# Performance work log

Measured on AMD Instinct MI355X. Metric: run time of the kernel, lower is better.

The kernel has to match this reference:

```python
"""Hybrid bidirectional encoder trunk, DEPTH layers, applied with one shared parameter set to two request batches.

Inputs:  x_prompt (BATCH, SEQ, D_MODEL), x_sample (DEC_BATCH, DEC_SEQ, D_MODEL), then the weights.
Outputs: (y_prompt (BATCH, SEQ, D_MODEL), y_sample (DEC_BATCH, DEC_SEQ, D_MODEL)).

Every layer: half-step SwiGLU FFN -> token mixing -> half-step SwiGLU FFN (macaron), each sub-layer
wrapped in sandwich RMSNorm (pre-norm and post-norm; the post-norm output is added to the residual).
Even layers: one combined input projection feeding two parallel head groups:
  A = chunked gMLP spatial gating (chunks of 128 positions, full 128x128 mixing matrix per head group),
  B = Conformer convolution module (GLU -> centred depthwise conv width 31 -> LayerNorm -> swish);
  outputs concatenated into one output projection.
Odd layers: C = FNet mixing, real part of the 2-D DFT over (positions, channels of each of 4 channel groups)
  of the normalised input, followed by a linear map.
"""
import jax, jax.numpy as jnp
from jax import lax

D_MODEL = 1024
BATCH = 1
SEQ = 16384
DEPTH = 2
DEC_BATCH = 16
DEC_SEQ = 2048

D_MIX = D_MODEL
D_A = D_MIX // 2
D_B = D_MIX - D_A
CHUNK = 128
A_HEADS = 4
A_HEAD_DIM = D_A // A_HEADS
CONV_WIDTH = 31
CONV_PAD = CONV_WIDTH // 2
C_GROUPS = 4
D_FF = ((8 * D_MODEL // 3 + 255) // 256) * 256
N_EVEN = (DEPTH + 1) // 2
EPS = 1e-6


def rms_norm(x, g):
    xf = x.astype(jnp.float32)
    y = xf * lax.rsqrt(jnp.mean(xf * xf, axis=-1, keepdims=True) + EPS)
    return (y * g.astype(jnp.float32)).astype(x.dtype)


def layer_norm(x, g, b):
    xf = x.astype(jnp.float32)
    mu = jnp.mean(xf, axis=-1, keepdims=True)
    xc = xf - mu
    var = jnp.mean(xc * xc, axis=-1, keepdims=True)
    y = xc * lax.rsqrt(var + EPS) * g.astype(jnp.float32) + b.astype(jnp.float32)
    return y.astype(x.dtype)


def swiglu(x, w_gate, w_up, w_down):
    return (jax.nn.silu(x @ w_gate) * (x @ w_up)) @ w_down


def mixer_ab(h, w_in, sg_ln_g, sg_ln_b, sg_w, sg_b, conv_w, conv_b, conv_ln_g, conv_ln_b, w_out):
    bsz, s, _ = h.shape
    proj = h @ w_in
    z = jax.nn.gelu(proj[..., :2 * D_A])
    u, v = z[..., :D_A], z[..., D_A:]
    v = layer_norm(v, sg_ln_g, sg_ln_b)
    v = v.reshape(bsz, s // CHUNK, CHUNK, A_HEADS, A_HEAD_DIM)
    sv = jnp.einsum('hqp,bnphc->bnqhc', sg_w, v) + sg_b.T[None, None, :, :, None]
    a_out = u * sv.reshape(bsz, s, D_A)
    g_in = proj[..., 2 * D_A:]
    c = g_in[..., :D_B] * jax.nn.sigmoid(g_in[..., D_B:])
    c = lax.conv_general_dilated(
        c, conv_w[:, None, :].astype(c.dtype), window_strides=(1,),
        padding=[(CONV_PAD, CONV_PAD)], dimension_numbers=('NWC', 'WIO', 'NWC'),
        feature_group_count=D_B) + conv_b
    c = jax.nn.silu(layer_norm(c, conv_ln_g, conv_ln_b))
    return jnp.concatenate([a_out, c], axis=-1) @ w_out


def mixer_c(h, w_out):
    bsz, s, d = h.shape
    hf = h.astype(jnp.float32).reshape(bsz, s, C_GROUPS, d // C_GROUPS)
    f = jnp.fft.fftn(hf, axes=(1, 3), norm='ortho').real.astype(h.dtype).reshape(bsz, s, d)
    return f @ w_out


def half_ffn(x, pre_g, w_gate, w_up, w_down, post_g):
    return x + 0.5 * rms_norm(swiglu(rms_norm(x, pre_g), w_gate, w_up, w_down), post_g)


def trunk(x, ffn_pre_g, ffn_w_gate, ffn_w_up, ffn_w_down, ffn_post_g,
          mix_pre_g, mix_w_out, mix_post_g, ab_w_in, sg_ln_g, sg_ln_b, sg_w, sg_b,
          conv_w, conv_b, conv_ln_g, conv_ln_b):
    for i in range(DEPTH):
        x = half_ffn(x, ffn_pre_g[i, 0], ffn_w_gate[i, 0], ffn_w_up[i, 0], ffn_w_down[i, 0], ffn_post_g[i, 0])
        h = rms_norm(x, mix_pre_g[i])
        if i % 2 == 0:
            e = i // 2
            m = mixer_ab(h, ab_w_in[e], sg_ln_g[e], sg_ln_b[e], sg_w[e], sg_b[e],
                         conv_w[e], conv_b[e], conv_ln_g[e], conv_ln_b[e], mix_w_out[i])
        else:
            m = mixer_c(h, mix_w_out[i])
        x = x + rms_norm(m, mix_post_g[i])
        x = half_ffn(x, ffn_pre_g[i, 1], ffn_w_gate[i, 1], ffn_w_up[i, 1], ffn_w_down[i, 1], ffn_post_g[i, 1])
    return x


def setup_inputs(seed: int = 0) -> dict:
    key = jax.random.key(seed)
    ks = jax.random.split(key, 19)
    f32 = jnp.float32

    def nrm(k, shape, scale):
        return jax.random.normal(k, shape, f32) * scale

    def gain(k, shape):
        return 1.0 + 0.02 * jax.random.normal(k, shape, f32)

    return {
        "x_prompt": nrm(ks[0], (BATCH, SEQ, D_MODEL), 1.0),
        "x_sample": nrm(ks[1], (DEC_BATCH, DEC_SEQ, D_MODEL), 1.0),
        "ffn_pre_g": gain(ks[2], (DEPTH, 2, D_MODEL)),
        "ffn_w_gate": nrm(ks[3], (DEPTH, 2, D_MODEL, D_FF), D_MODEL ** -0.5),
        "ffn_w_up": nrm(ks[4], (DEPTH, 2, D_MODEL, D_FF), D_MODEL ** -0.5),
        "ffn_w_down": nrm(ks[5], (DEPTH, 2, D_FF, D_MODEL), D_FF ** -0.5),
        "ffn_post_g": gain(ks[6], (DEPTH, 2, D_MODEL)),
        "mix_pre_g": gain(ks[7], (DEPTH, D_MODEL)),
        "mix_w_out": nrm(ks[8], (DEPTH, D_MIX, D_MODEL), D_MIX ** -0.5),
        "mix_post_g": gain(ks[9], (DEPTH, D_MODEL)),
        "ab_w_in": nrm(ks[10], (N_EVEN, D_MODEL, 2 * D_A + 2 * D_B), D_MODEL ** -0.5),
        "sg_ln_g": gain(ks[11], (N_EVEN, D_A)),
        "sg_ln_b": nrm(ks[12], (N_EVEN, D_A), 0.02),
        "sg_w": nrm(ks[13], (N_EVEN, A_HEADS, CHUNK, CHUNK), CHUNK ** -0.5),
        "sg_b": gain(ks[14], (N_EVEN, A_HEADS, CHUNK)),
        "conv_w": nrm(ks[15], (N_EVEN, CONV_WIDTH, D_B), CONV_WIDTH ** -0.5),
        "conv_b": nrm(ks[16], (N_EVEN, D_B), 0.02),
        "conv_ln_g": gain(ks[17], (N_EVEN, D_B)),
        "conv_ln_b": nrm(ks[18], (N_EVEN, D_B), 0.02),
    }


def reference(x_prompt, x_sample, ffn_pre_g, ffn_w_gate, ffn_w_up, ffn_w_down, ffn_post_g,
              mix_pre_g, mix_w_out, mix_post_g, ab_w_in, sg_ln_g, sg_ln_b, sg_w, sg_b,
              conv_w, conv_b, conv_ln_g, conv_ln_b):
    params = (ffn_pre_g, ffn_w_gate, ffn_w_up, ffn_w_down, ffn_post_g,
              mix_pre_g, mix_w_out, mix_post_g, ab_w_in, sg_ln_g, sg_ln_b, sg_w, sg_b,
              conv_w, conv_b, conv_ln_g, conv_ln_b)
    y_prompt = trunk(x_prompt, *params)
    y_sample = trunk(x_sample, *params)
    return (y_prompt, y_sample)
```

## Files before the change

### kernel.hip

```cpp
#include <hip/hip_runtime.h>
#include <hip/hip_bf16.h>
#include <hip/hip_cooperative_groups.h>
#include <cstdio>
namespace cg = cooperative_groups;

typedef unsigned short u16;
typedef unsigned int u32;
typedef __attribute__((ext_vector_type(8))) short bf16x8;
typedef __attribute__((ext_vector_type(16))) float f32x16;
typedef __attribute__((ext_vector_type(4))) float f32x4;
#define DEVI __device__ __forceinline__

#ifndef REP_BIG
#define REP_BIG 1
#endif
#ifndef REP_SMALL
#define REP_SMALL 1
#endif
#ifndef REP_BAR
#define REP_BAR 1
#endif
constexpr int T = 49152;
constexpr int TP = 16384;
constexpr int D = 1024;
// ... 351 lines not shown
  typedef PreRows Pre;
  DEVI Pre prefetch(const Unit& u, int wr, int fr) const {
    Pre q;
#pragma unroll
    for (int ai = 0; ai < 2; ++ai)
#pragma unroll
      for (int m = 0; m < 4; ++m) q.s[ai][m] = stat[u.pm * BM + wr * 64 + fr + ai * HALF + m * 16];
    return q;
  }
  DEVI void operator()(const f32x4 (&acc)[2][2][4][2], const Unit& u, int wr, int wc, int fr, int fq, const Pre& pre) const {
    const int row0 = u.pm * BM + wr * 64 + fr, col0 = u.pn * 128 + wc * 32 + 8 * fq;
#pragma unroll
    for (int ai = 0; ai < 2; ++ai)
#pragma unroll
      for (int m = 0; m < 4; ++m) {
        const int row = row0 + ai * HALF + m * 16;
        const float r = rsqrtf(pre.s[ai][m] * (1.f / 1024.f) + EPS);
        const float rn = -1.4426950408889634f * r, rr = r * r;
        f32x4 o0, o1;
#pragma unroll
        for (int j = 0; j < 4; ++j) {
          const float g0 = acc[ai][0][m][0][j], g1 = acc[ai][0][m][1][j];
          o0[j] = (g0 * acc[ai][1][m][0][j]) * (rr * __builtin_amdgcn_rcpf(1.f + __builtin_amdgcn_exp2f(g0 * rn)));
          o1[j] = (g1 * acc[ai][1][m][1][j]) * (rr * __builtin_amdgcn_rcpf(1.f + __builtin_amdgcn_exp2f(g1 * rn)));
        }
        u32x4 w; w.x = pack2(o0[0], o0[1]); w.y = pack2(o0[2], o0[3]); w.z = pack2(o1[0], o1[1]); w.w = pack2(o1[2], o1[3]);
        __builtin_nontemporal_store(w, (u32x4*)(act + (size_t)row * FF + col0));
      }
  }
};
struct EpiStore {
  static constexpr bool PERM = true;
  u16* O; int ldc; int gelu_pn; const float* stat;
  typedef PreRows Pre;
  DEVI Pre prefetch(const Unit& u, int wr, int fr) const {
    Pre q;
#pragma unroll
    for (int ai = 0; ai < 2; ++ai)
#pragma unroll
      for (int m = 0; m < 4; ++m) q.s[ai][m] = stat ? stat[u.pm * BM + wr * 64 + fr + ai * HALF + m * 16] : 0.f;
    return q;
  }
  DEVI void operator()(const f32x4 (&acc)[2][2][4][2], const Unit& u, int wr, int wc, int fr, int fq, const Pre& pre) const {
    const int row0 = u.pm * BM + wr * 64 + fr, col0 = u.pn * BM + wc * 32 + 8 * fq;
    const bool ge = u.pn < gelu_pn;
#pragma unroll
    for (int ai = 0; ai < 2; ++ai)
#pragma unroll
      for (int m = 0; m < 4; ++m) {
        const int row = row0 + ai * HALF + m * 16;
        const float r = stat ? rsqrtf(pre.s[ai][m] * (1.f / 1024.f) + EPS) : 1.f;
        u16* rowp = O + (size_t)row * ldc + col0;
#pragma unroll
        for (int bj = 0; bj < 2; ++bj) {
          f32x4 v0 = acc[ai][bj][m][0] * r, v1 = acc[ai][bj][m][1] * r;
          if (ge) {
#pragma unroll
            for (int j = 0; j < 4; ++j) { v0[j] = geluf_(v0[j]); v1[j] = geluf_(v1[j]); }
          }
          u32x4 w; w.x = pack2(v0[0], v0[1]); w.y = pack2(v0[2], v0[3]); w.z = pack2(v1[0], v1[1]); w.w = pack2(v1[2], v1[3]);
          *(u32x4*)(rowp + bj * HALF) = w;
        }
      }
  }
};
template <bool SAMPLE>
struct AddrF1 {
  const char *A, *H; unsigned rowA, rowB; size_t hA, hB;
  DEVI AddrF1(const u16* T1, const u16* H_) : A((const char*)T1), H((const char*)H_), rowA(512), rowB((SAMPLE ? 16 : 128) * 2048), hA((size_t)128 * 512), hB(2048) {}
  DEVI const char* a(const Unit& u) const { const int g = SAMPLE ? (u.pn >> 7) : (u.pn >> 6); return A + (size_t)g * 512 * 512 + (size_t)u.pm * 256 * 512; }
  DEVI const char* b(const Unit& u) const {
    if (SAMPLE) { const int g = u.pn >> 7, bb = (u.pn >> 3) & 15, pair = u.pn & 7; return H + ((size_t)(TP + bb * 2048 + 2 * pair) * 1024 + g * 256) * 2; }
    const int g = u.pn >> 6, pair = u.pn & 63; return H + ((size_t)(2 * pair) * 1024 + g * 256) * 2;
  }
};
template <bool SAMPLE>
struct EpiF1 {
  static constexpr bool PERM = false;
  u16* Zt;
  typedef PreNone Pre;
  DEVI Pre prefetch(const Unit&, int, int) const { return Pre{}; }
  DEVI void operator()(const f32x4 (&acc)[2][2][4][2], const Unit& u, int wr, int wc, int fr, int fq, const Pre&) const {
    const int s = u.pm;
    const int g = SAMPLE ? (u.pn >> 7) : (u.pn >> 6);
    const int bb = (u.pn >> 3) & 15;
    const int pair = SAMPLE ? (u.pn & 7) : (u.pn & 63);
#pragma unroll
    for (int ai = 0; ai < 2; ++ai)
#pragma unroll
      for (int m = 0; m < 4; ++m) {
        const int cp = g * 256 + 128 * ai + 64 * wr + 16 * m + fr;
#pragma unroll
        for (int bj = 0; bj < 2; ++bj) {
          const int n2 = 2 * pair + bj;
          const long rowz = SAMPLE ? (((long)cp * 16 + bb) * 16 + n2) : ((long)cp * 128 + n2);
          u16* dst = Zt + (rowz * 2 + s) * 128 + 32 * wc + 4 * fq;
#pragma unroll
          for (int n = 0; n < 2; ++n) {
            const f32x4 v = acc[ai][bj][m][n];
            uint2 o; o.x = pack2(v[0], v[1]); o.y = pack2(v[2], v[3]);
            *(uint2*)(dst + 16 * n) = o;
          }
        }
      }
  }
};
template <bool SAMPLE>
struct EpiFA {
  static constexpr bool PERM = false;
  u16* Yt;
  typedef PreNone Pre;
  DEVI Pre prefetch(const Unit&, int, int) const { return Pre{}; }
  DEVI void operator()(const f32x4 (&acc)[2][2][4][2], const Unit& u, int wr, int wc, int fr, int fq, const Pre&) const {
    constexpr float W = SAMPLE ? (6.283185307179586f / 2048.f) : (6.283185307179586f / 16384.f);
#pragma unroll
    for (int m = 0; m < 4; ++m) {
      int k1 = 64 * wr + 16 * m + fr;
      asm volatile("" : "+v"(k1));
#pragma unroll
      for (int n = 0; n < 2; ++n) {
        const int n2 = SAMPLE ? 4 * fq : (32 * wc + 16 * n + 4 * fq);
        float ct[4], st[4];
#pragma unroll
        for (int j = 0; j < 4; ++j) {
          const float ang = (float)((n2 + j) * k1) * W;
          ct[j] = __cosf(ang);
          st[j] = __sinf(ang);
        }
#pragma unroll
        for (int bj = 0; bj < 2; ++bj) {
          unsigned off;
          if (SAMPLE) off = ((unsigned)((8 * bj + 2 * wc + n) * 128 + k1) * 1024u + (unsigned)u.pn) * 32u + (unsigned)n2;
          else off = (unsigned)k1 * 262144u + (unsigned)(2 * u.pn + bj) * 256u + (unsigned)n2;
          const f32x4 re = acc[0][bj][m][n], im = acc[1][bj][m][n];
          uint2 o;
          o.x = pack2(re[0] * ct[0] + im[0] * st[0], re[1] * ct[1] + im[1] * st[1]);
          o.y = pack2(re[2] * ct[2] + im[2] * st[2], re[3] * ct[3] + im[3] * st[3]);
          *(uint2*)(Yt + off) = o;
          o.x = pack2(im[0] * ct[0] - re[0] * st[0], im[1] * ct[1] - re[1] * st[1]);
          o.y = pack2(im[2] * ct[2] - re[2] * st[2], im[3] * ct[3] - re[3] * st[3]);
          *(uint2*)(Yt + off + (SAMPLE ? 16 : 128)) = o;
        }
        __builtin_amdgcn_sched_barrier(0);
      }
    }
  }
};
}

template <bool SAMPLE>
DEVI void phase_f1_pg8(const int TIDX, const Params& p, LAS unsigned char* ldsl) {
  pg8::Gemm g{nullptr, nullptr, 512, SAMPLE ? 131072 : 65536, 256};
  pg8::AddrF1<SAMPLE> ad((const u16*)(p.ws + WS_T1), (const u16*)(p.ws + WS_H));
  pg8::EpiF1<SAMPLE> E{(u16*)(p.ws + WS_BIG) + (SAMPLE ? (size_t)262144 * 256 : 0)};
  pg8::gemm_phase_ad(TIDX, ldsl, g, ad, E);
}
template <bool SAMPLE>
DEVI void phase_fa_pg8(const int TIDX, const Params& p, LAS unsigned char* ldsl) {
  pg8::Gemm g{(const u16*)(p.ws + WS_T2), (const u16*)(p.ws + WS_BIG) + (SAMPLE ? (size_t)262144 * 256 : 0), 256, SAMPLE ? 262144 : 131072, 256};
  pg8::EpiFA<SAMPLE> E{(u16*)(p.ws + WS_BIG) + (SAMPLE ? (size_t)0 : (size_t)131072 * 256)};
  pg8::gemm_phase(TIDX, ldsl, g, E);
}


DEVI void phase_g1(const int TIDX, const Params& p, int f, LAS unsigned char* ldsl) {
  pg8::Gemm g{(const u16*)(p.ws + WS_XB), (const u16*)(p.ws + WS_WGU) + (size_t)(f & 1) * 5632 * 1024, T, 5632, 1024};
  pg8::EpiSwiglu E{(u16*)(p.ws + WS_BIG), (const float*)(p.ws + WS_STAT)};
  pg8::gemm_phase(TIDX, ldsl, g, E);
}
DEVI void phase_g2(const int TIDX, const Params& p, int f, LAS unsigned char* ldsl) {
  pg8::Gemm g{(const u16*)(p.ws + WS_BIG), (const u16*)(p.ws + WS_WD) + (size_t)(f & 1) * 1024 * 2816, T, 1024, FF};
  pg8::EpiStore E{(u16*)(p.ws + WS_H), 1024, 0, nullptr};
  pg8::gemm_phase(TIDX, ldsl, g, E);
}
DEVI void phase_gin(const int TIDX, const Params& p, LAS unsigned char* ldsl) {
  pg8::Gemm g{(const u16*)(p.ws + WS_XB), (const u16*)(p.ws + WS_WIN), T, 2048, 1024};
  pg8::EpiStore E{(u16*)(p.ws + WS_BIG), 2048, 4, (const float*)(p.ws + WS_STAT)};
  pg8::gemm_phase(TIDX, ldsl, g, E);
}
DEVI void phase_gout(const int TIDX, const Params& p, int layer, LAS unsigned char* ldsl) {
  pg8::Gemm g{(const u16*)(p.ws + WS_H), (const u16*)(p.ws + WS_WOUT) + (size_t)layer * 1024 * 1024, T, 1024, 1024};
  pg8::EpiStore E{(u16*)(p.ws + WS_BIG), 1024, 0, nullptr};
  pg8::gemm_phase(TIDX, ldsl, g, E);
}

DEVI void phase_sgu(const int TIDX, const Params& p, u16* lds) {
  const int SB = TIDX >> 8, TID = TIDX & 255;
  lds += SB * 32768;
  const u16* vt = (const u16*)(p.ws + WS_BIG) + (size_t)T * 2048;
  const u16* sgw = (const u16*)(p.ws + WS_SGW);
  const u16* proj = (const u16*)(p.ws + WS_BIG);
  u16* cat = (u16*)(p.ws + WS_H);
  const int ntiles = 768;
  const int lane = TID & 63, wave = TID >> 6, wm = wave >> 1, wn = wave & 1;
  for (int t = 2 * blockIdx.x + SB; t < ntiles; t += 2 * gridDim.x) {
    int mt, nt;
    tile_map(t, 1, mt, nt);
    const int head = mt / 192;
    f32x16 acc[4][2];
    const long arow0 = (long)mt * 256;
    gemm_mainloop(TID, vt, [=](int r) { return (arow0 + r) * 128; }, sgw + head * 128 * 128, 128, 128, lds, acc);
#pragma unroll
    for (int nb = 0; nb < 2; ++nb) {
      const int q = wn * 64 + nb * 32 + (lane & 31);
      const float bias = p.sg_b[head * 128 + q];
#pragma unroll
      for (int mb = 0; mb < 4; ++mb)
#pragma unroll
        for (int rg = 0; rg < 4; ++rg) {
          int rh = (mt % 192) * 256 + wm * 128 + mb * 32 + rg * 8 + (lane >> 5) * 4;
          int chunk = rh >> 7, c = rh & 127;
          long token = (long)chunk * 128 + q;
          uint2 uv = *(const uint2*)(proj + token * 2048 + head * 128 + c);
          float o0 = (acc[mb][nb][rg * 4 + 0] + bias) * bf_lo(uv.x);
          float o1 = (acc[mb][nb][rg * 4 + 1] + bias) * bf_hi(uv.x);
          float o2 = (acc[mb][nb][rg * 4 + 2] + bias) * bf_lo(uv.y);
          float o3 = (acc[mb][nb][rg * 4 + 3] + bias) * bf_hi(uv.y);
          uint2 ov;
          ov.x = pack2(o0, o1);
          ov.y = pack2(o2, o3);
          *(uint2*)(cat + token * 1024 + head * 128 + c) = ov;
        }
    }
  }
}

template <bool SAMPLE>
DEVI void phase_f1(const int TIDX, const Params& p, u16* lds) {
  const int SB = TIDX >> 8, TID = TIDX & 255;
  lds += SB * 32768;
  const u16* H = (const u16*)(p.ws + WS_H);
  const u16* T1 = (const u16*)(p.ws + WS_T1);
  u16* Zt = (u16*)(p.ws + WS_BIG);
  const int NT = 16, MT = SAMPLE ? 128 : 64, ntiles = MT * NT;
  const int lane = TID & 63, wave = TID >> 6, wm = wave >> 1, wn = wave & 1;
  for (int t = 2 * blockIdx.x + SB; t < ntiles; t += 2 * gridDim.x) {
    int mt, nt;
    tile_map(t, NT, mt, nt);
    const int g = nt >> 2, nq = nt & 3;
    f32x16 acc[4][2];
    if (SAMPLE) {
      const long tb = TP + (long)(mt >> 3) * 2048 + 2 * (mt & 7);
      gemm_mainloop(TID, H, [=](int r) { return (tb + (long)(r & 127) * 16 + (r >> 7)) * 1024 + g * 256; },
                    T1 + (size_t)nq * 128 * 256, 256, 256, lds, acc);
    } else {
      const long tb = 2 * mt;
      gemm_mainloop(TID, H, [=](int r) { return (tb + (long)(r & 127) * 128 + (r >> 7)) * 1024 + g * 256; },
                    T1 + (size_t)nq * 128 * 256, 256, 256, lds, acc);
    }
    const int s = nq >> 1;
#pragma unroll
    for (int nb = 0; nb < 2; ++nb) {
      const int cp = g * 256 + (nq & 1) * 128 + wn * 64 + nb * 32 + (lane & 31);
      long rowz;
      if (SAMPLE) rowz = ((long)cp * 16 + (mt >> 3)) * 16 + 2 * (mt & 7) + wm;
      else rowz = (long)cp * 128 + 2 * mt + wm;
      u16* dst = Zt + (rowz * 2 + s) * 128;
#pragma unroll
      for (int mb = 0; mb < 4; ++mb)
#pragma unroll
        for (int rg = 0; rg < 4; ++rg) {
          int n1 = mb * 32 + rg * 8 + (lane >> 5) * 4;
          uint2 ov;
          ov.x = pack2(acc[mb][nb][rg * 4 + 0], acc[mb][nb][rg * 4 + 1]);
          ov.y = pack2(acc[mb][nb][rg * 4 + 2], acc[mb][nb][rg * 4 + 3]);
          *(uint2*)(dst + n1) = ov;
        }
    }
  }
}

template <bool SAMPLE>
DEVI void phase_fa(const int TIDX, const Params& p, u16* lds) {
  const int SB = TIDX >> 8, TID = TIDX & 255;
  lds += SB * 32768;
  const u16* Zt = (const u16*)(p.ws + WS_BIG);
  const u16* T2 = (const u16*)(p.ws + WS_T2);
  u16* Yt = (u16*)(p.ws + WS_BIG) + (SAMPLE ? (size_t)262144 * 256 : (size_t)131072 * 256);
  const int NT = 2, MT = SAMPLE ? 1024 : 512, ntiles = MT * NT;
  const int lane = TID & 63, wave = TID >> 6, wm = wave >> 1, wn = wave & 1;
  for (int t = 2 * blockIdx.x + SB; t < ntiles; t += 2 * gridDim.x) {
    int mt, nt;
    tile_map(t, NT, mt, nt);
    f32x16 acc[4][2];
    const long arow0 = (long)mt * 256;
    gemm_mainloop(TID, Zt, [=](int r) { return (arow0 + r) * 256; }, T2 + (size_t)nt * 128 * 256, 256, 256, lds, acc);
    const int k1 = 32 * (nt * 2 + wn) + (lane & 31);
#pragma unroll
    for (int mb = 0; mb < 4; ++mb)
#pragma unroll
      for (int rg = 0; rg < 4; ++rg) {
        const long row = arow0 + wm * 128 + mb * 32 + rg * 8 + (lane >> 5) * 4;
        float yr[4], yi[4];
        int n2;
        u16 *dre, *dim_;
        if (SAMPLE) {
          n2 = (int)(row & 15);
          int b = (int)((row >> 4) & 15);
          int cp = (int)(row >> 8);
          u16* base = Yt + ((((long)b * 128 + k1) * 1024 + cp) * 2) * 16 + n2;
          dre = base;
          dim_ = base + 16;
        } else {
          n2 = (int)(row & 127);
          int cp = (int)(row >> 7);
          u16* base = Yt + (((long)k1 * 1024 + cp) * 2) * 128 + n2;
          dre = base;
          dim_ = base + 128;
        }
#pragma unroll
        for (int i = 0; i < 4; ++i) {
          float re = acc[mb][0][rg * 4 + i], im = acc[mb][1][rg * 4 + i];
          float ang = (float)((n2 + i) * k1) * (SAMPLE ? (6.283185307179586f / 2048.f) : (6.283185307179586f / 16384.f));
          float ct = __cosf(ang), st = __sinf(ang);
          yr[i] = re * ct + im * st;
          yi[i] = im * ct - re * st;
        }
        uint2 o;
        o.x = pack2(yr[0], yr[1]);
        o.y = pack2(yr[2], yr[3]);
        *(uint2*)dre = o;
        o.x = pack2(yi[0], yi[1]);
        o.y = pack2(yi[2], yi[3]);
        *(uint2*)dim_ = o;
      }
  }
}

DEVI void phase_fb_prompt(const int TIDX, const Params& p, u16* lds) {
  const int SB = TIDX >> 8, TID = TIDX & 255;
  lds += SB * 32768;
  const u16* Yt = (const u16*)(p.ws + WS_BIG) + (size_t)131072 * 256;
  const u16* T3 = (const u16*)(p.ws + WS_T3);
  u16* f = (u16*)(p.ws + WS_H);
  const int ntiles = 512;
  const int lane = TID & 63, wave = TID >> 6, wm = wave >> 1, wn = wave & 1;
  for (int t = 2 * blockIdx.x + SB; t < ntiles; t += 2 * gridDim.x) {
    int mt, nt;
    tile_map(t, 1, mt, nt);
    f32x16 acc[4][2];
    const long arow0 = (long)mt * 256;
    gemm_mainloop(TID, Yt, [=](int r) { return (arow0 + r) * 256; }, T3, 256, 256, lds, acc);
#pragma unroll
    for (int nb = 0; nb < 2; ++nb) {
      const int k2 = wn * 64 + nb * 32 + (lane & 31);
#pragma unroll
      for (int mb = 0; mb < 4; ++mb)
#pragma unroll
        for (int rg = 0; rg < 4; ++rg) {
          long row = arow0 + wm * 128 + mb * 32 + rg * 8 + (lane >> 5) * 4;
          int k1 = (int)(row >> 10), cp = (int)(row & 1023);
          long token = k1 + 128 * k2;
          uint2 o;
          o.x = pack2(acc[mb][nb][rg * 4 + 0], acc[mb][nb][rg * 4 + 1]);
          o.y = pack2(acc[mb][nb][rg * 4 + 2], acc[mb][nb][rg * 4 + 3]);
          *(uint2*)(f + token * 1024 + cp) = o;
        }
    }
  }
}

DEVI void phase_fb_sample(const int TIDX, const Params& p) {
  const u16* Yt = (const u16*)(p.ws + WS_BIG);
  u16* f = (u16*)(p.ws + WS_H);
  const int lane = TIDX & 63, wave = TIDX >> 6;
  const int col = lane & 15, kg = lane >> 4;
  bf16x8 bfrag;
#pragma unroll
  for (int j = 0; j < 8; ++j) {
    int k = kg * 8 + j, s = k >> 4, n2 = k & 15;
    int ph = (col * n2) & 15;
    float v = (s == 0 ? cospif((float)ph * 0.125f) : sinpif((float)ph * 0.125f)) * 0.25f;
    bfrag[j] = (short)f2bf(v);
  }
  const int G = 131072;
  const int nw = gridDim.x * 8;
  for (int g0 = blockIdx.x * 8 + wave; g0 < G; g0 += 4 * nw) {
    bf16x8 afrag[4];
#pragma unroll
    for (int i = 0; i < 4; ++i) {
      const long row0 = (long)(g0 + i * nw) * 16;
      afrag[i] = *(const bf16x8*)(Yt + (row0 + (lane & 15)) * 32 + kg * 8);
    }
#pragma unroll
    for (int i = 0; i < 4; ++i) {
      f32x4 acc = {0.f, 0.f, 0.f, 0.f};
      acc = __builtin_amdgcn_mfma_f32_16x16x32_bf16(afrag[i], bfrag, acc, 0, 0, 0);
      const long row = (long)(g0 + i * nw) * 16 + 4 * kg;
      const int cp = (int)(row & 1023), k1 = (int)((row >> 10) & 127), b = (int)(row >> 17);
      const long token = TP + (long)b * 2048 + k1 + 128 * col;
      uint2 o;
      o.x = pack2(acc[0], acc[1]);
      o.y = pack2(acc[2], acc[3]);
      *(uint2*)(f + token * 1024 + cp) = o;
    }
  }
}

DEVI void phase_norm(const int TIDX, const Params& p, int mode, const u16* y, float scale, const float* post_g) {
  u16* xb = (u16*)(p.ws + WS_XB);
  float* stat = (float*)(p.ws + WS_STAT);
  const int lane = TIDX & 63, wave = TIDX >> 6;
  const int stride = gridDim.x * 8;
  int row = blockIdx.x * 8 + wave;
  if (mode == 0) {
    for (; row < T; row += stride) {
      const float* xsrc = row < TP ? p.xp + (long)row * 1024 : p.xs + (long)(row - TP) * 1024;
      float ss = 0.f;
#pragma unroll
      for (int j = 0; j < 2; ++j) {
        const float4 a = *(const float4*)(xsrc + j * 512 + lane * 8), b = *(const float4*)(xsrc + j * 512 + lane * 8 + 4);
        ss += a.x * a.x + a.y * a.y + a.z * a.z + a.w * a.w + b.x * b.x + b.y * b.y + b.z * b.z + b.w * b.w;
        uint4 o;
        o.x = pack2(a.x, a.y); o.y = pack2(a.z, a.w); o.z = pack2(b.x, b.y); o.w = pack2(b.z, b.w);
        *(uint4*)(xb + (long)row * 1024 + j * 512 + lane * 8) = o;
      }
      ss = wave_sum(ss, lane);
      if (lane == 0) stat[row] = ss;
    }
    return;
  }
  float gp[2][8];
#pragma unroll
  for (int j = 0; j < 2; ++j) {
    const float4 g0 = *(const float4*)(post_g + j * 512 + lane * 8), g1 = *(const float4*)(post_g + j * 512 + lane * 8 + 4);
    gp[j][0] = g0.x * scale; gp[j][1] = g0.y * scale; gp[j][2] = g0.z * scale; gp[j][3] = g0.w * scale;
    gp[j][4] = g1.x * scale; gp[j][5] = g1.y * scale; gp[j][6] = g1.z * scale; gp[j][7] = g1.w * scale;
  }
  uint4 yv[2], xr[2];
  if (row < T) {
#pragma unroll
    for (int j = 0; j < 2; ++j) {
      yv[j] = *(const uint4*)(y + (long)row * 1024 + j * 512 + lane * 8);
      xr[j] = *(const uint4*)(xb + (long)row * 1024 + j * 512 + lane * 8);
    }
  }
  while (row < T) {
    const int nrow = row + stride;
    uint4 yn[2], xn[2];
    if (nrow < T) {
#pragma unroll
      for (int j = 0; j < 2; ++j) {
        yn[j] = *(const uint4*)(y + (long)nrow * 1024 + j * 512 + lane * 8);
        xn[j] = *(const uint4*)(xb + (long)nrow * 1024 + j * 512 + lane * 8);
      }
    } else {
#pragma unroll
      for (int j = 0; j < 2; ++j) { yn[j] = yv[j]; xn[j] = xr[j]; }
    }
    float xv[2][8], yf[2][8];
    float ss = 0.f;
#pragma unroll
    for (int j = 0; j < 2; ++j) {
      yf[j][0] = bf_lo(yv[j].x); yf[j][1] = bf_hi(yv[j].x); yf[j][2] = bf_lo(yv[j].y); yf[j][3] = bf_hi(yv[j].y);
      yf[j][4] = bf_lo(yv[j].z); yf[j][5] = bf_hi(yv[j].z); yf[j][6] = bf_lo(yv[j].w); yf[j][7] = bf_hi(yv[j].w);
      xv[j][0] = bf_lo(xr[j].x); xv[j][1] = bf_hi(xr[j].x); xv[j][2] = bf_lo(xr[j].y); xv[j][3] = bf_hi(xr[j].y);
      xv[j][4] = bf_lo(xr[j].z); xv[j][5] = bf_hi(xr[j].z); xv[j][6] = bf_lo(xr[j].w); xv[j][7] = bf_hi(xr[j].w);
#pragma unroll
      for (int e = 0; e < 8; ++e) ss += yf[j][e] * yf[j][e];
    }
    ss = wave_sum(ss, lane);
    const float r = rsqrtf(ss * (1.f / 1024.f) + EPS);
    float sx = 0.f;
#pragma unroll
    for (int j = 0; j < 2; ++j)
#pragma unroll
      for (int e = 0; e < 8; ++e) {
        xv[j][e] += yf[j][e] * r * gp[j][e];
        sx += xv[j][e] * xv[j][e];
      }
    if (mode == 2) {
#pragma unroll
      for (int j = 0; j < 2; ++j) {
        float4 a, b;
        a.x = xv[j][0]; a.y = xv[j][1]; a.z = xv[j][2]; a.w = xv[j][3]; b.x = xv[j][4]; b.y = xv[j][5]; b.z = xv[j][6]; b.w = xv[j][7];
        *(float4*)(p.out + (long)row * 1024 + j * 512 + lane * 8) = a;
        *(float4*)(p.out + (long)row * 1024 + j * 512 + lane * 8 + 4) = b;
      }
    } else {
#pragma unroll
      for (int j = 0; j < 2; ++j) {
        uint4 o;
        o.x = pack2(xv[j][0], xv[j][1]); o.y = pack2(xv[j][2], xv[j][3]); o.z = pack2(xv[j][4], xv[j][5]); o.w = pack2(xv[j][6], xv[j][7]);
        *(uint4*)(xb + (long)row * 1024 + j * 512 + lane * 8) = o;
      }
      sx = wave_sum(sx, lane);
      if (lane == 0) stat[row] = sx;
      if (mode == 3) {
        const float rx = rsqrtf(sx * (1.f / 1024.f) + EPS);
        u16* hrow = (u16*)(p.ws + WS_H) + (long)row * 1024;
#pragma unroll
        for (int j = 0; j < 2; ++j) {
          uint4 o;
          o.x = pack2(xv[j][0] * rx, xv[j][1] * rx); o.y = pack2(xv[j][2] * rx, xv[j][3] * rx);
          o.z = pack2(xv[j][4] * rx, xv[j][5] * rx); o.w = pack2(xv[j][6] * rx, xv[j][7] * rx);
          *(uint4*)(hrow + j * 512 + lane * 8) = o;
        }
      }
    }
#pragma unroll
    for (int j = 0; j < 2; ++j) { yv[j] = yn[j]; xr[j] = xn[j]; }
    row = nrow;
  }
}

DEVI void tconv_tile(const int TIDX, const float* __restrict__ src, int ldsrc, u16* __restrict__ dst, int lddst, int k0, int n0, int rm,
                     float* tl, const float* __restrict__ kscale) {
  const int tid = TIDX;
  {
    const int nn4 = (tid & 15) * 4, kk = tid >> 4;
#pragma unroll
    for (int i = 0; i < 4; ++i) {
      float4 v = *(const float4*)(src + (long)(k0 + kk + 16 * i) * ldsrc + n0 + nn4);
      const float ks = kscale ? kscale[k0 + kk + 16 * i] : 1.f;
      float* d = tl + (kk + 16 * i) * 65 + nn4;
      d[0] = v.x * ks; d[1] = v.y * ks; d[2] = v.z * ks; d[3] = v.w * ks;
// ... 131 lines not shown
          sm[i] += shx(sm[i], m, lane);
          sq[i] += shx(sq[i], m, lane);
        }
      }
#pragma unroll
      for (int i = 0; i < 8; ++i) {
        const float mean = sm[i] * (1.f / 512.f);
        const float var = fmaxf(sq[i] * (1.f / 512.f) - mean * mean, 0.f);
        const float r = rsqrtf(var + EPS);
        ldt[lane * LR + pos0 + i] = f2bf((bf2f(h0[i]) - mean) * r * g0 + b0);
        ldt[(lane + 64) * LR + pos0 + i] = f2bf((bf2f(h1[i]) - mean) * r * g1 + b1);
      }
    }
    __syncthreads();
#pragma unroll
    for (int it = 0; it < 8; ++it) {
      int item = it * 256 + tid, pg = item & 15, c = item >> 4;
      const uint2* s2 = (const uint2*)(ldt + c * LR + pg * 8);
      uint2 lo = s2[0], hi = s2[1];
      uint4 o;
      o.x = lo.x; o.y = lo.y; o.z = hi.x; o.w = hi.y;
      *(uint4*)(vt + (((long)head * 384 + chunk) * 128 + c) * 128 + pg * 8) = o;
    }
    __syncthreads();
  }
}

template <int RR>
struct ConvRow {
  static DEVI void run(const u32* lc, int tid, const float (&w)[31][2], float (&o)[32][2]) {
    const u32 cv = lc[RR * 256 + tid];
    const float c0 = bf_lo(cv), c1 = bf_hi(cv);
#pragma unroll
    for (int j = 0; j < 31; ++j) {
      const int tt = RR - j;
      if (tt >= 0 && tt < 32) {
        o[tt][0] += w[j][0] * c0;
        o[tt][1] += w[j][1] * c1;
      }
    }
    ConvRow<RR + 1>::run(lc, tid, w, o);
  }
};
template <>
struct ConvRow<62> {
  static DEVI void run(const u32*, int, const float (&)[31][2], float (&)[32][2]) {}
};

DEVI void phase_conv(const int TIDX, const Params& p, unsigned char* ldsb) {
  const int SB = TIDX >> 8, TID = TIDX & 255;
  ldsb += SB * 65536;
  const u16* proj = (const u16*)(p.ws + WS_BIG);
  u16* cat = (u16*)(p.ws + WS_H);
  u32* lc = (u32*)ldsb;
  float* lf = (float*)ldsb;
  const int lane = TID & 63, wave = TID >> 6, tid = TID;
  float w[31][2];
#pragma unroll
  for (int j = 0; j < 31; ++j) {
    float2 wv = *(const float2*)(p.conv_w + j * 512 + 2 * tid);
    w[j][0] = wv.x;
    w[j][1] = wv.y;
  }
  const float2 cb = *(const float2*)(p.conv_b + 2 * tid);
  float lg[8], lb[8];
#pragma unroll
  for (int j = 0; j < 8; ++j) {
    lg[j] = p.conv_ln_g[lane * 8 + j];
    lb[j] = p.conv_ln_b[lane * 8 + j];
  }
  for (int t = 2 * blockIdx.x + SB; t < 1536; t += 2 * gridDim.x) {
    const int t0 = t * 32;
    int seq_lo, seq_hi;
    if (t0 < TP) { seq_lo = 0; seq_hi = TP; }
    else { seq_lo = TP + ((t0 - TP) >> 11) * 2048; seq_hi = seq_lo + 2048; }
#pragma unroll 1
    for (int r0 = 0; r0 < 64; r0 += 32) {
      u32 av[32], gv[32];
#pragma unroll
      for (int i = 0; i < 32; ++i) {
        const int tok = t0 - 15 + r0 + i;
        av[i] = 0; gv[i] = 0;
        if (r0 + i < 62 && tok >= seq_lo && tok < seq_hi) {
          av[i] = *(const u32*)(proj + (long)tok * 2048 + 1024 + 2 * tid);
          gv[i] = *(const u32*)(proj + (long)tok * 2048 + 1536 + 2 * tid);
        }
      }
#pragma unroll
      for (int i = 0; i < 32; ++i) {
        if (r0 + i < 62)
          lc[(r0 + i) * 256 + tid] = pack2(bf_lo(av[i]) * sigmoidf_(bf_lo(gv[i])), bf_hi(av[i]) * sigmoidf_(bf_hi(gv[i])));
      }
    }
    float o[32][2];
#pragma unroll
    for (int i = 0; i < 32; ++i) { o[i][0] = cb.x; o[i][1] = cb.y; }
    ConvRow<0>::run(lc, tid, w, o);
    __syncthreads();
#pragma unroll
    for (int i = 0; i < 32; ++i) {
      float2 ov; ov.x = o[i][0]; ov.y = o[i][1];
      *(float2*)(lf + i * 512 + 2 * tid) = ov;
    }
    __syncthreads();
#pragma unroll 1
    for (int ib = 0; ib < 2; ++ib) {
      float v[4][8], sm[4], sq[4];
#pragma unroll
      for (int i = 0; i < 4; ++i) {
        const int tl = wave * 8 + ib * 4 + i;
        const float4 v0 = *(const float4*)(lf + tl * 512 + lane * 8);
        const float4 v1 = *(const float4*)(lf + tl * 512 + lane * 8 + 4);
        v[i][0] = v0.x; v[i][1] = v0.y; v[i][2] = v0.z; v[i][3] = v0.w; v[i][4] = v1.x; v[i][5] = v1.y; v[i][6] = v1.z; v[i][7] = v1.w;
        sm[i] = ((v0.x + v0.y) + (v0.z + v0.w)) + ((v1.x + v1.y) + (v1.z + v1.w));
      }
#pragma unroll
      for (int m = 32; m >= 1; m >>= 1)
#pragma unroll
        for (int i = 0; i < 4; ++i) sm[i] += shx(sm[i], m, lane);
#pragma unroll
      for (int i = 0; i < 4; ++i) {
        const float mean = sm[i] * (1.f / 512.f);
        sq[i] = 0.f;
#pragma unroll
        for (int j = 0; j < 8; ++j) { v[i][j] -= mean; sq[i] += v[i][j] * v[i][j]; }
      }
#pragma unroll
      for (int m = 32; m >= 1; m >>= 1)
#pragma unroll
        for (int i = 0; i < 4; ++i) sq[i] += shx(sq[i], m, lane);
#pragma unroll
      for (int i = 0; i < 4; ++i) {
        const int tl = wave * 8 + ib * 4 + i;
        const float r = rsqrtf(sq[i] * (1.f / 512.f) + EPS);
#pragma unroll
        for (int j = 0; j < 8; ++j) v[i][j] = siluf_(v[i][j] * r * lg[j] + lb[j]);
        uint4 ov;
        ov.x = pack2(v[i][0], v[i][1]); ov.y = pack2(v[i][2], v[i][3]); ov.z = pack2(v[i][4], v[i][5]); ov.w = pack2(v[i][6], v[i][7]);
        *(uint4*)(cat + (long)(t0 + tl) * 1024 + 512 + lane * 8) = ov;
      }
    }
    __syncthreads();
  }
}

__global__ void __launch_bounds__(512, 2) fwd_megakernel(Params p) {
  cg::grid_group grid = cg::this_grid();
  extern __shared__ __attribute__((aligned(16))) unsigned char lds_raw[];
  u16* lds = (u16*)lds_raw;
  LAS unsigned char* ldsl = (LAS unsigned char*)lds_raw;
  __shared__ uint4 xb_words;
  if (threadIdx.x == 0) xb_words = make_uint4(0u, 0u, 0u, 0u);
  __syncthreads();
  XcdBarrier xb = xcd_barrier_post((int)threadIdx.x, (unsigned*)(p.ws + WS_BAR), (volatile LAS3 unsigned*)&xb_words);
#ifndef PROBE_DUP
#define PROBE_DUP 0
#endif
#if PROBE_DUP
  static constexpr unsigned char prog[] = {0, 1, 1, 2, 2, 3, 4, 4, 5, 6, 7, 7, 19, 17, 17, 18, 18, 35, 33, 33, 34, 34, 51, 8, 9, 10, 11, 12, 13, 23, 23, 67, 49, 49, 50, 50, 83};
#else
  static constexpr unsigned char prog[] = {0, 1, 2, 3, 4, 5, 6, 7, 19, 17, 18, 35, 33, 34, 51, 8, 9, 10, 12, 13, 23, 67, 49, 50, 83};
#endif
  constexpr int NPH = (int)sizeof(prog);
#pragma unroll 1
  for (int ph = 0; ph < NPH; ++ph) {
    const int op = prog[ph] & 15, arg = prog[ph] >> 4;
    const int reps = (op == 1 || op == 2 || op == 4 || op == 7) ? REP_BIG : ((op == 5 || op == 6 || op >= 8) ? REP_SMALL : 1);
    for (int rep = 0; rep < reps; ++rep) {
      if (rep) { int t2 = threadIdx.x; asm volatile("" : "+v"(t2)); xcd_barrier(t2, xb); }
      int tid = threadIdx.x;
      asm volatile("" : "+v"(tid));
    switch (op) {
        case 0:
          phase_prep(tid, p, (float*)lds_raw);
          phase_norm(tid, p, 0, nullptr, 0.f, nullptr);
          break;
        case 1:
          phase_g1(tid, p, arg, ldsl);
          if (arg < 3) {
            if (gridDim.x == 256) prep_ffn_in_tail(tid, p, arg + 1, (float*)lds_raw);
            else prep_ffn_all(tid, p, arg + 1, (float*)lds_raw);
          }
          break;
        case 2: phase_g2(tid, p, arg, ldsl); break;
        case 3: {
          const bool mix = (arg == 1 || arg == 4);
          const int fidx = (arg == 0) ? 0 : (arg == 2) ? 1 : (arg == 3) ? 2 : 3;
          const float* post = mix ? p.mix_post_g + (arg == 1 ? 0 : 1024) : p.ffn_post_g + fidx * 1024;
          phase_norm(tid, p, arg == 5 ? 2 : (arg == 3 ? 3 : 1), (const u16*)(p.ws + (mix ? WS_BIG : WS_H)), mix ? 1.0f : 0.5f, post);
        } break;
        case 4: phase_gin(tid, p, ldsl); break;
        case 5:
          phase_lnv(tid, p, lds);
          phase_conv(tid, p, lds_raw);
          break;
        case 6: phase_sgu(tid, p, lds); break;
        case 7: phase_gout(tid, p, arg, ldsl); break;
        case 8: phase_f1_pg8<false>(tid, p, ldsl); break;
        case 9: phase_fa_pg8<false>(tid, p, ldsl); break;
        case 10: phase_fb_prompt(tid, p, lds); phase_f1_pg8<true>(tid, p, ldsl); break;
        case 12: phase_fa_pg8<true>(tid, p, ldsl); break;
        default: phase_fb_sample(tid, p); break;
      }
    }
    if (ph != NPH - 1) for (int rb = 0; rb < REP_BAR; ++rb) {
      if (p.ws == nullptr) grid_barrier(grid);
      { int t2 = threadIdx.x; asm volatile("" : "+v"(t2)); xcd_barrier(t2, xb); }
    }
  }
}

extern "C" void kernel_launch(void* const* d_in, const int* in_sizes, int n_in, void* d_out, int out_size, void* d_ws,
                              size_t ws_size, hipStream_t stream) {
  static int grid_blocks = 0;
  if (!grid_blocks) {
    int dev = 0, cus = 0, per_cu = 0;
    (void)hipGetDevice(&dev);
    (void)hipDeviceGetAttribute(&cus, hipDeviceAttributeMultiprocessorCount, dev);
    (void)hipFuncSetAttribute((const void*)fwd_megakernel, hipFuncAttributeMaxDynamicSharedMemorySize, 131072);
    (void)hipOccupancyMaxActiveBlocksPerMultiprocessor(&per_cu, fwd_megakernel, 512, 131072);
    if (per_cu > 1) per_cu = 1;
    if (per_cu < 1) per_cu = 1;
    grid_blocks = cus * per_cu;
    if (ws_size < WS_END) {
      fprintf(stderr, "workspace too small: %zu < %zu\n", ws_size, (size_t)WS_END);
      grid_blocks = -1;
    }
  }
  if (grid_blocks < 0) return;
  Params p{};
  p.xp = (const float*)d_in[0]; p.xs = (const float*)d_in[1]; p.ffn_pre_g = (const float*)d_in[2];
  p.w_gate = (const float*)d_in[3]; p.w_up = (const float*)d_in[4]; p.w_down = (const float*)d_in[5];
  p.ffn_post_g = (const float*)d_in[6]; p.mix_pre_g = (const float*)d_in[7]; p.mix_w_out = (const float*)d_in[8];
  p.mix_post_g = (const float*)d_in[9]; p.ab_w_in = (const float*)d_in[10]; p.sg_ln_g = (const float*)d_in[11];
  p.sg_ln_b = (const float*)d_in[12]; p.sg_w = (const float*)d_in[13]; p.sg_b = (const float*)d_in[14];
  p.conv_w = (const float*)d_in[15]; p.conv_b = (const float*)d_in[16]; p.conv_ln_g = (const float*)d_in[17];
  p.conv_ln_b = (const float*)d_in[18];
  p.out = (float*)d_out;
  p.ws = (unsigned char*)d_ws;
  (void)hipMemsetAsync((unsigned char*)d_ws + WS_BAR, 0, 16384, stream);
  void* args[] = {&p};
  hipError_t e = hipLaunchCooperativeKernel((void*)fwd_megakernel, dim3(grid_blocks), dim3(512), args, 131072, stream);
  if (e != hipSuccess) fprintf(stderr, "cooperative launch failed: %s (grid %d)\n", hipGetErrorString(e), grid_blocks);
}
```

Baseline: 4.450 ms.

## Merge prompt and sample FNet DFT phases to drop grid barriers

```diff
diff --git a/kernel.hip b/kernel.hip
--- a/kernel.hip
+++ b/kernel.hip
@@ -527,13 +527,13 @@
 DEVI void phase_f1_pg8(const int TIDX, const Params& p, LAS unsigned char* ldsl) {
   pg8::Gemm g{nullptr, nullptr, 512, SAMPLE ? 131072 : 65536, 256};
   pg8::AddrF1<SAMPLE> ad((const u16*)(p.ws + WS_T1), (const u16*)(p.ws + WS_H));
-  pg8::EpiF1<SAMPLE> E{(u16*)(p.ws + WS_BIG) + (SAMPLE ? (size_t)262144 * 256 : 0)};
+  pg8::EpiF1<SAMPLE> E{(u16*)(p.ws + WS_BIG) + (SAMPLE ? (size_t)131072 * 256 : 0)};
   pg8::gemm_phase_ad(TIDX, ldsl, g, ad, E);
 }
 template <bool SAMPLE>
 DEVI void phase_fa_pg8(const int TIDX, const Params& p, LAS unsigned char* ldsl) {
-  pg8::Gemm g{(const u16*)(p.ws + WS_T2), (const u16*)(p.ws + WS_BIG) + (SAMPLE ? (size_t)262144 * 256 : 0), 256, SAMPLE ? 262144 : 131072, 256};
-  pg8::EpiFA<SAMPLE> E{(u16*)(p.ws + WS_BIG) + (SAMPLE ? (size_t)0 : (size_t)131072 * 256)};
+  pg8::Gemm g{(const u16*)(p.ws + WS_T2), (const u16*)(p.ws + WS_BIG) + (SAMPLE ? (size_t)131072 * 256 : 0), 256, SAMPLE ? 262144 : 131072, 256};
+  pg8::EpiFA<SAMPLE> E{(u16*)p.out + (SAMPLE ? (size_t)131072 * 256 : 0)};
   pg8::gemm_phase(TIDX, ldsl, g, E);
 }
 
@@ -705,7 +705,7 @@
 DEVI void phase_fb_prompt(const int TIDX, const Params& p, u16* lds) {
   const int SB = TIDX >> 8, TID = TIDX & 255;
   lds += SB * 32768;
-  const u16* Yt = (const u16*)(p.ws + WS_BIG) + (size_t)131072 * 256;
+  const u16* Yt = (const u16*)p.out;
   const u16* T3 = (const u16*)(p.ws + WS_T3);
   u16* f = (u16*)(p.ws + WS_H);
   const int ntiles = 512;
@@ -736,7 +736,7 @@
 }
 
 DEVI void phase_fb_sample(const int TIDX, const Params& p) {
-  const u16* Yt = (const u16*)(p.ws + WS_BIG);
+  const u16* Yt = (const u16*)p.out + (size_t)131072 * 256;
   u16* f = (u16*)(p.ws + WS_H);
   const int lane = TIDX & 63, wave = TIDX >> 6;
   const int col = lane & 15, kg = lane >> 4;
@@ -1174,6 +1174,7 @@
   __shared__ uint4 xb_words;
   if (threadIdx.x == 0) xb_words = make_uint4(0u, 0u, 0u, 0u);
   __syncthreads();
+  const int wave_s = __builtin_amdgcn_readfirstlane((int)(threadIdx.x >> 6));
   XcdBarrier xb = xcd_barrier_post((int)threadIdx.x, (unsigned*)(p.ws + WS_BAR), (volatile LAS3 unsigned*)&xb_words);
 #ifndef PROBE_DUP
 #define PROBE_DUP 0
@@ -1181,7 +1182,7 @@
 #if PROBE_DUP
   static constexpr unsigned char prog[] = {0, 1, 1, 2, 2, 3, 4, 4, 5, 6, 7, 7, 19, 17, 17, 18, 18, 35, 33, 33, 34, 34, 51, 8, 9, 10, 11, 12, 13, 23, 23, 67, 49, 49, 50, 50, 83};
 #else
-  static constexpr unsigned char prog[] = {0, 1, 2, 3, 4, 5, 6, 7, 19, 17, 18, 35, 33, 34, 51, 8, 9, 10, 12, 13, 23, 67, 49, 50, 83};
+  static constexpr unsigned char prog[] = {0, 1, 2, 3, 4, 5, 6, 7, 19, 17, 18, 35, 33, 34, 51, 8, 9, 10, 23, 67, 49, 50, 83};
 #endif
   constexpr int NPH = (int)sizeof(prog);
 #pragma unroll 1
@@ -1218,11 +1219,24 @@
           break;
         case 6: phase_sgu(tid, p, lds); break;
         case 7: phase_gout(tid, p, arg, ldsl); break;
-        case 8: phase_f1_pg8<false>(tid, p, ldsl); break;
-        case 9: phase_fa_pg8<false>(tid, p, ldsl); break;
-        case 10: phase_fb_prompt(tid, p, lds); phase_f1_pg8<true>(tid, p, ldsl); break;
-        case 12: phase_fa_pg8<true>(tid, p, ldsl); break;
-        default: phase_fb_sample(tid, p); break;
+        case 8: {
+          unsigned am0 = ~0u; asm volatile("" : "+s"(am0)); int t2 = wave_s * 64 + (int)__builtin_amdgcn_mbcnt_hi(am0, __builtin_amdgcn_mbcnt_lo(am0, 0u)); asm volatile("" : "+v"(t2));
+          phase_f1_pg8<false>(t2, p, ldsl);
+          unsigned am = ~0u; asm volatile("" : "+s"(am)); int t3 = wave_s * 64 + (int)__builtin_amdgcn_mbcnt_hi(am, __builtin_amdgcn_mbcnt_lo(am, 0u)); asm volatile("" : "+v"(t3));
+          phase_f1_pg8<true>(t3, p, ldsl);
+        } break;
+        case 9: {
+          unsigned am0 = ~0u; asm volatile("" : "+s"(am0)); int t2 = wave_s * 64 + (int)__builtin_amdgcn_mbcnt_hi(am0, __builtin_amdgcn_mbcnt_lo(am0, 0u)); asm volatile("" : "+v"(t2));
+          phase_fa_pg8<false>(t2, p, ldsl);
+          unsigned am = ~0u; asm volatile("" : "+s"(am)); int t3 = wave_s * 64 + (int)__builtin_amdgcn_mbcnt_hi(am, __builtin_amdgcn_mbcnt_lo(am, 0u)); asm volatile("" : "+v"(t3));
+          phase_fa_pg8<true>(t3, p, ldsl);
+        } break;
+        default: {
+          unsigned am0 = ~0u; asm volatile("" : "+s"(am0)); int t2 = wave_s * 64 + (int)__builtin_amdgcn_mbcnt_hi(am0, __builtin_amdgcn_mbcnt_lo(am0, 0u)); asm volatile("" : "+v"(t2));
+          phase_fb_prompt(t2, p, lds);
+          unsigned am = ~0u; asm volatile("" : "+s"(am)); int t3 = wave_s * 64 + (int)__builtin_amdgcn_mbcnt_hi(am, __builtin_amdgcn_mbcnt_lo(am, 0u)); asm volatile("" : "+v"(t3));
+          phase_fb_sample(t3, p);
+        } break;
       }
     }
     if (ph != NPH - 1) for (int rb = 0; rb < REP_BAR; ++rb) {
```

Result: no change. 4.398 ms (-1.2%).
